# Optimization experiments

Hardware: AMD Instinct MI355X
Metric: run time of the kernel (lower is better)

The kernel has to match this reference:

```python
"""One inference step of a single-layer hybrid decoder trunk: a Griffin-style parallel-branch mixer block
with sandwich RMSNorm and adaLN conditioning, run on a prompt group and a sample group that share weights.

Branches (all read the same normalised, conditioned input h):
  A: chunked causal gMLP spatial gating, u * (tril(W_s) v_norm + b), 8 channel groups x 128 ch, chunks of 128.
  B: causal dilated sliding-window attention (LongNet mixture). Pattern g in (128,1),(512,4),(2048,16) uses
     8 heads of dim 64. Head slot j of each pattern attends the positions at distances 0, d, 2d, ..., window,
     with keys gathered by stride. The three slot-j outputs are combined, weighted by their softmax
     denominators. NoPE.
Each branch is gated by SiLU(own gate path), projected to D_MODEL, merged by per-channel sigmoid gates from h,
then passed through one output projection.

Inputs:
  x_prompt (BATCH, SEQ, D_MODEL), x_sample (DEC_BATCH, DEC_SEQ, D_MODEL)
  cache_kv_w128  (DEPTH, DEC_BATCH, min(128, PAST_LEN), 2, 8, 64)   last K/V rows of pattern (128,1)
  cache_kv_w512  (DEPTH, DEC_BATCH, min(512, PAST_LEN), 2, 8, 64)   pattern (512,4)
  cache_kv_w2048 (DEPTH, DEC_BATCH, min(2048, PAST_LEN), 2, 8, 64)  pattern (2048,16)
  c_prompt (BATCH, D_MODEL), c_sample (DEC_BATCH, D_MODEL), then the weights.
Outputs (tuple):
  y_prompt (BATCH, SEQ, D_MODEL), y_sample (DEC_BATCH, DEC_SEQ, D_MODEL),
  kv_w128_prompt (DEPTH, BATCH, min(128,SEQ), 2, 8, 64), kv_w512_prompt (DEPTH, BATCH, min(512,SEQ), 2, 8, 64),
  kv_w2048_prompt (DEPTH, BATCH, min(2048,SEQ), 2, 8, 64),
  kv_w128_sample (DEPTH, DEC_BATCH, DEC_SEQ, 2, 8, 64), kv_w512_sample (same), kv_w2048_sample (same),
  v_chunk_sample (DEPTH, DEC_BATCH, DEC_SEQ, 1024): normalised v rows of the newly opened gMLP chunk.
"""
import jax, jax.numpy as jnp
from jax import lax
import numpy as np

D_MODEL = 1024
BATCH = 8
SEQ = 2048
DEPTH = 1
DEC_BATCH = 32
DEC_SEQ = 8
PAST_LEN = 16384

CHUNK = 128
A_WIDTH = D_MODEL
A_GROUPS = 8
A_GROUP_DIM = A_WIDTH // A_GROUPS
HEAD_DIM = 64
B_SLOTS = 8
DILATED_PAIRS = ((128, 1), (512, 4), (2048, 16))
N_GROUPS_B = len(DILATED_PAIRS)
B_QKV = N_GROUPS_B * B_SLOTS * HEAD_DIM
B_OUT = B_SLOTS * HEAD_DIM
N_BRANCH = 2
IN_SIZES = (A_WIDTH, A_WIDTH, A_WIDTH, B_QKV, B_QKV, B_QKV, B_OUT, N_BRANCH * D_MODEL)
D_IN = sum(IN_SIZES)
SPLIT_IDX = tuple(int(i) for i in np.cumsum(IN_SIZES)[:-1])
EPS = 1e-6
NEG = -1e30


def _rmsnorm(x, g):
    x32 = x.astype(jnp.float32)
    y = x32 * lax.rsqrt(jnp.mean(x32 * x32, axis=-1, keepdims=True) + EPS)
    return (y * g.astype(jnp.float32)).astype(x.dtype)


def _layernorm(x, g, b):
    x32 = x.astype(jnp.float32)
    mu = jnp.mean(x32, axis=-1, keepdims=True)
    var = jnp.mean(jnp.square(x32 - mu), axis=-1, keepdims=True)
    y = (x32 - mu) * lax.rsqrt(var + EPS)
    return (y * g.astype(jnp.float32) + b.astype(jnp.float32)).astype(x.dtype)


def _dilated_prompt(q, k, v, window, dilation):
    """Causal dilated window attention over a full sequence.
    q, k, v: (B, S, H, Dh). Positions t = m*d + r are split into d strided subsequences. In each one the
    pattern becomes a causal band of n_back = window/d previous keys plus self. This band is computed with
    blocks of n_back queries attending their own block and the previous one.
    Returns unnormalised acc (B,S,H,Dh), running max m (B,S,H), denominator l (B,S,H)."""
    b, s, h, dh = q.shape
    n_back = window // dilation
    blk = n_back
    L = s // dilation
    nb = -(-L // blk)
    lp = nb * blk

    def to_phase(a):
        return a.reshape(b, L, dilation, h, dh).transpose(0, 2, 1, 3, 4)

    qp = jnp.pad(to_phase(q), ((0, 0), (0, 0), (0, lp - L), (0, 0), (0, 0)))
    pad_kv = ((0, 0), (0, 0), (blk, lp - L), (0, 0), (0, 0))
    kp = jnp.pad(to_phase(k), pad_kv)
    vp = jnp.pad(to_phase(v), pad_kv)

    def two_blocks(a):
        prev = a[:, :, :lp].reshape(b, dilation, nb, blk, h, dh)
        cur = a[:, :, blk:].reshape(b, dilation, nb, blk, h, dh)
        return jnp.concatenate([prev, cur], axis=3)

    kb, vb = two_blocks(kp), two_blocks(vp)
    qb = qp.reshape(b, dilation, nb, blk, h, dh)
    scores = jnp.einsum("bdnqhc,bdnkhc->bdnhqk", qb, kb).astype(jnp.float32) * (HEAD_DIM ** -0.5)
    qi = np.arange(lp).reshape(nb, blk, 1)
    ki = (np.arange(nb)[:, None, None] - 1) * blk + np.arange(2 * blk)[None, None, :]
    dist = qi - ki
    mask = (dist >= 0) & (dist <= n_back) & (ki >= 0)
    scores = jnp.where(mask[None, None, :, None], scores, NEG)
    m = jnp.max(scores, axis=-1)
    p = jnp.exp(scores - m[..., None])
    l = jnp.sum(p, axis=-1)
    acc = jnp.einsum("bdnhqk,bdnkhc->bdnqhc", p, vb.astype(jnp.float32))
    acc = acc.reshape(b, dilation, lp, h, dh)[:, :, :L].transpose(0, 2, 1, 3, 4).reshape(b, s, h, dh)

    def stat_back(a):
        a = a.transpose(0, 1, 2, 4, 3).reshape(b, dilation, lp, h)[:, :, :L]
        return a.transpose(0, 2, 1, 3).reshape(b, s, h)

    return acc, stat_back(m), stat_back(l)


def _dilated_sample(q, k, v, kv_cache, window, dilation):
    """New tokens read the window buffer plus themselves. Keys are gathered by stride.
    q, k, v: (Bd, T, H, Dh); kv_cache: (Bd, Lw, 2, H, Dh)."""
    lw = kv_cache.shape[1]
    t = q.shape[1]
    n_keys = window // dilation + 1
    k_all = jnp.concatenate([kv_cache[:, :, 0], k], axis=1)
    v_all = jnp.concatenate([kv_cache[:, :, 1], v], axis=1)
    idx = lw + np.arange(t)[:, None] - dilation * np.arange(n_keys)[None, :]
    valid = idx >= 0
    idx = np.maximum(idx, 0)
    kg = k_all[:, idx]
    vg = v_all[:, idx]
    scores = jnp.einsum("bthc,btkhc->bthk", q, kg).astype(jnp.float32) * (HEAD_DIM ** -0.5)
    scores = jnp.where(valid[None, :, None, :], scores, NEG)
    m = jnp.max(scores, axis=-1)
    p = jnp.exp(scores - m[..., None])
    l = jnp.sum(p, axis=-1)
    acc = jnp.einsum("bthk,btkhc->bthc", p, vg.astype(jnp.float32))
    return acc, m, l


def _layer(x, c, kv_caches, w_cond, b_cond, g_pre, w_in, ln_v_g, ln_v_b,
           w_spatial, b_spatial, w_proj_a, w_proj_b, w_out, g_post):
    bsz, s, _ = x.shape
    mod = jax.nn.silu(c) @ w_cond + b_cond
    shift, scale, gate = jnp.split(mod, 3, axis=-1)
    h = _rmsnorm(x, g_pre) * (1 + scale[:, None, :]) + shift[:, None, :]
    proj = h @ w_in
    u_a, v_a, z_a, q, k, v, z_b, gate_logits = jnp.split(proj, SPLIT_IDX, axis=-1)

    v_n = _layernorm(v_a, ln_v_g, ln_v_b)
    causal = np.tril(np.ones((CHUNK, CHUNK), dtype=bool))
    w_sp = jnp.where(causal[None], w_spatial, 0)
    if kv_caches is None:
        vg = v_n.reshape(bsz, s // CHUNK, CHUNK, A_GROUPS, A_GROUP_DIM)
        zs = jnp.einsum("gts,bnsgc->bntgc", w_sp, vg) + b_spatial.T[None, None, :, :, None]
    else:
        vg = v_n.reshape(bsz, s, A_GROUPS, A_GROUP_DIM)
        zs = jnp.einsum("gts,bsgc->btgc", w_sp[:, :s, :s], vg) + b_spatial[:, :s].T[None, :, :, None]
    y_a = u_a * zs.reshape(bsz, s, A_WIDTH) * jax.nn.silu(z_a)

    q = q.reshape(bsz, s, N_GROUPS_B, B_SLOTS, HEAD_DIM)
    k = k.reshape(bsz, s, N_GROUPS_B, B_SLOTS, HEAD_DIM)
    v = v.reshape(bsz, s, N_GROUPS_B, B_SLOTS, HEAD_DIM)
    accs, ms, ls, kv_rows = [], [], [], []
    for gi, (window, dilation) in enumerate(DILATED_PAIRS):
        qg, kg, vg_ = q[:, :, gi], k[:, :, gi], v[:, :, gi]
        if kv_caches is None:
            acc, m, l = _dilated_prompt(qg, kg, vg_, window, dilation)
            kv_rows.append(jnp.stack([kg, vg_], axis=2)[:, s - min(window, s):])
        else:
            acc, m, l = _dilated_sample(qg, kg, vg_, kv_caches[gi], window, dilation)
            kv_rows.append(jnp.stack([kg, vg_], axis=2))
        accs.append(acc)
        ms.append(m)
        ls.append(l)
    ms = jnp.stack(ms)
    m_all = jnp.max(ms, axis=0)
    wts = jnp.exp(ms - m_all)
    den = jnp.sum(wts * jnp.stack(ls), axis=0)
    attn = jnp.sum(wts[..., None] * jnp.stack(accs), axis=0) / den[..., None]
    y_b = attn.reshape(bsz, s, B_OUT).astype(x.dtype) * jax.nn.silu(z_b)

    g_a, g_b = jnp.split(jax.nn.sigmoid(gate_logits), 2, axis=-1)
    merged = g_a * (y_a @ w_proj_a) + g_b * (y_b @ w_proj_b)
    out = merged @ w_out
    x_new = x + gate[:, None, :] * _rmsnorm(out, g_post)
    return x_new, kv_rows, v_n


def setup_inputs(seed: int = 0) -> dict:
    key = jax.random.key(seed)
    ks = jax.random.split(key, 24)
    f32 = jnp.float32

    def nrm(k_, shape, scale=1.0):
        return jax.random.normal(k_, shape, f32) * scale

    def cache_shape(window):
        return (DEPTH, DEC_BATCH, min(window, PAST_LEN), 2, B_SLOTS, HEAD_DIM)

    return {
        "x_prompt": nrm(ks[0], (BATCH, SEQ, D_MODEL)),
        "x_sample": nrm(ks[1], (DEC_BATCH, DEC_SEQ, D_MODEL)),
        "cache_kv_w128": nrm(ks[2], cache_shape(DILATED_PAIRS[0][0])),
        "cache_kv_w512": nrm(ks[3], cache_shape(DILATED_PAIRS[1][0])),
        "cache_kv_w2048": nrm(ks[4], cache_shape(DILATED_PAIRS[2][0])),
        "c_prompt": nrm(ks[5], (BATCH, D_MODEL)),
        "c_sample": nrm(ks[6], (DEC_BATCH, D_MODEL)),
        "w_cond": nrm(ks[7], (DEPTH, D_MODEL, 3 * D_MODEL), D_MODEL ** -0.5),
        "b_cond": nrm(ks[8], (DEPTH, 3 * D_MODEL), 0.02),
        "g_pre": 1.0 + nrm(ks[9], (DEPTH, D_MODEL), 0.02),
        "w_in": nrm(ks[10], (DEPTH, D_MODEL, D_IN), D_MODEL ** -0.5),
        "ln_v_g": 1.0 + nrm(ks[11], (DEPTH, A_WIDTH), 0.02),
        "ln_v_b": nrm(ks[12], (DEPTH, A_WIDTH), 0.02),
        "w_spatial": nrm(ks[13], (DEPTH, A_GROUPS, CHUNK, CHUNK), CHUNK ** -0.5),
        "b_spatial": 1.0 + nrm(ks[14], (DEPTH, A_GROUPS, CHUNK), 0.02),
        "w_proj_a": nrm(ks[15], (DEPTH, A_WIDTH, D_MODEL), A_WIDTH ** -0.5),
        "w_proj_b": nrm(ks[16], (DEPTH, B_OUT, D_MODEL), B_OUT ** -0.5),
        "w_out": nrm(ks[17], (DEPTH, D_MODEL, D_MODEL), D_MODEL ** -0.5),
        "g_post": 1.0 + nrm(ks[18], (DEPTH, D_MODEL), 0.02),
    }


def reference(x_prompt, x_sample, cache_kv_w128, cache_kv_w512, cache_kv_w2048, c_prompt, c_sample,
              w_cond, b_cond, g_pre, w_in, ln_v_g, ln_v_b, w_spatial, b_spatial,
              w_proj_a, w_proj_b, w_out, g_post):
    caches = (cache_kv_w128, cache_kv_w512, cache_kv_w2048)
    y_p, y_s = x_prompt, x_sample
    kv_p = [[] for _ in DILATED_PAIRS]
    kv_s = [[] for _ in DILATED_PAIRS]
    v_rows = []
    for layer in range(DEPTH):
        params = (w_cond[layer], b_cond[layer], g_pre[layer], w_in[layer], ln_v_g[layer], ln_v_b[layer],
                  w_spatial[layer], b_spatial[layer], w_proj_a[layer], w_proj_b[layer], w_out[layer],
                  g_post[layer])
        y_p, rows_p, _ = _layer(y_p, c_prompt, None, *params)
        layer_caches = (caches[0][layer], caches[1][layer], caches[2][layer])
        y_s, rows_s, v_n_s = _layer(y_s, c_sample, layer_caches, *params)
        for gi in range(N_GROUPS_B):
            kv_p[gi].append(rows_p[gi])
            kv_s[gi].append(rows_s[gi])
        v_rows.append(v_n_s)
    return (y_p, y_s,
            jnp.stack(kv_p[0]), jnp.stack(kv_p[1]), jnp.stack(kv_p[2]),
            jnp.stack(kv_s[0]), jnp.stack(kv_s[1]), jnp.stack(kv_s[2]),
            jnp.stack(v_rows))
```

## Files before the change

### kernel.hip

```cpp
#include <hip/hip_runtime.h>
#include <hip/hip_cooperative_groups.h>
#include <cstdio>
#include <cstdint>
namespace cg = cooperative_groups;
namespace pg8 {
#define PG8_LAS __attribute__((address_space(3)))
typedef unsigned short bf16_t;
typedef short bf16x8 __attribute__((ext_vector_type(8)));
typedef float f32x4 __attribute__((ext_vector_type(4)));
typedef unsigned u32x4 __attribute__((ext_vector_type(4)));
constexpr int BM = 256, BK = 64, HALF = 128, HTB = HALF * BK * 2  , STAGE_BYTES = 8 * HTB, NXCD = 8, WGM = 8;

__host__ __device__ __forceinline__ int lds_byte(int r, int c) { const int st = (r >> 4) * 2 + (c >> 5), rr = r & 15, cc = c & 31, ob = rr * 64 + cc * 2; return st * 1024 + (ob ^ (((ob >> 9) & 1) << 5)); }
__host__ __device__ __forceinline__ void stage_rc(int b, int& R, int& C) { const int st = b / 1024, sb = b % 1024, swz = sb ^ (((sb >> 9) & 1) << 5); R = (st >> 1) * 16 + swz / 64; C = (st & 1) * 32 + (swz % 64) / 2; }
__host__ __device__ __forceinline__ int perm32(int rho) { const int n = rho >> 4, i = rho & 15; return 8 * (i >> 2) + 4 * n + (i & 3); }

struct Unit { int pm, pn; };
struct Gemm { const bf16_t* A; const bf16_t* Bt; int M, N, K; };

struct StaticOrder {
    int nM, nN, nwg, G, c;
    __host__ __device__ void init(int M, int N, int G_, int c_) { nM = M / BM; nN = N / BM; nwg = nM * nN; G = G_; c = c_; }
    __host__ __device__ bool next(int i, Unit& u) const {
        const long L = (long)i * G + c; if (L >= nwg) return false;
// ... 307 lines not shown
                        r[1] = (1.f + __expf(-fmaxf(bfhi(gb.x), -60.f))) * __builtin_amdgcn_rcpf(1.f + __expf(-bfhi(ga.x)));
                        r[2] = (1.f + __expf(-fmaxf(bflo(gb.y), -60.f))) * __builtin_amdgcn_rcpf(1.f + __expf(-bflo(ga.y)));
                        r[3] = (1.f + __expf(-fmaxf(bfhi(gb.y), -60.f))) * __builtin_amdgcn_rcpf(1.f + __expf(-bfhi(ga.y)));
                        acc[ai][bj][m][n] *= r;
                        __builtin_amdgcn_sched_barrier(0); }
                asm volatile("" ::: "memory"); }
    }
    __device__ __forceinline__ void operator()(const f32x4 (&acc)[2][2][4][2], const Unit& u, int wr, int wc, int fr, int fq) const {
        const int row0 = u.pm * BM + wr * 64 + fr; const int colt = u.pn * BM + wc * 32 + 8 * fq;
#pragma unroll
        for (int ai = 0; ai < 2; ++ai)
#pragma unroll
            for (int m = 0; m < 4; ++m) { const size_t row = (size_t)(row0 + ai * HALF + m * 16); const bf16_t* gp = P + row * DIN + C_GB + colt;
#pragma unroll
                for (int bj = 0; bj < 2; ++bj) { const u32x4 gw = *(const u32x4*)(gp + bj * HALF); const f32x4 a0 = acc[ai][bj][m][0], a1 = acc[ai][bj][m][1];
                    const float b[8] = {bflo(gw.x), bfhi(gw.x), bflo(gw.y), bfhi(gw.y), bflo(gw.z), bfhi(gw.z), bflo(gw.w), bfhi(gw.w)};
                    float o[8];
#pragma unroll
                    for (int e = 0; e < 8; ++e) o[e] = (e < 4 ? a0[e & 3] : a1[e & 3]) * __builtin_amdgcn_rcpf(1.f + __expf(-fmaxf(b[e], -60.f)));
                    u32x4 w; w.x = cvt_pk_bf16(o[0], o[1]); w.y = cvt_pk_bf16(o[2], o[3]); w.z = cvt_pk_bf16(o[4], o[5]); w.w = cvt_pk_bf16(o[6], o[7]);
                    *(u32x4*)(mrg + row * DM + colt + bj * HALF) = w; } }
    }
};
struct EpiF32 {
    static constexpr bool PERM = true, AFTER_DRAIN = false, HAS_MID = false; static constexpr int MID_T = -1;
    bf16_t* O;
    __device__ __forceinline__ void operator()(const f32x4 (&acc)[2][2][4][2], const Unit& u, int wr, int wc, int fr, int fq) const {
        const int row0 = u.pm * BM + wr * 64 + fr; const int colt = u.pn * BM + wc * 32 + 8 * fq;
#pragma unroll
        for (int ai = 0; ai < 2; ++ai)
#pragma unroll
            for (int m = 0; m < 4; ++m) { bf16_t* pp = O + (size_t)(row0 + ai * HALF + m * 16) * DM + colt;
#pragma unroll
                for (int bj = 0; bj < 2; ++bj) { const f32x4 v0 = acc[ai][bj][m][0], v1 = acc[ai][bj][m][1];
                    u32x4 w; w.x = cvt_pk_bf16(v0[0], v0[1]); w.y = cvt_pk_bf16(v0[2], v0[3]); w.z = cvt_pk_bf16(v1[0], v1[1]); w.w = cvt_pk_bf16(v1[2], v1[3]);
                    *(u32x4*)(pp + bj * HALF) = w; } }
    }
};
}

__device__ __forceinline__ void p0_transpose_item(const float* W, int K, int N, bf16* WT, int ldk, int koff, LAS float* scr, int item, int lane) {
    const int nblk = N / 32, kb = item / nblk, nb = item % nblk, k0 = 64 * kb, n0 = 32 * nb;
#pragma unroll
    for (int i = 0; i < 32; ++i) { const int kk = 2 * i + (lane >> 5); scr[kk * 33 + (lane & 31)] = W[(size_t)(k0 + kk) * N + n0 + (lane & 31)]; }
    LDS_WAIT(); asm volatile("" ::: "memory");
    const int c = lane & 7;
#pragma unroll
    for (int j = 0; j < 4; ++j) { const int n = (lane >> 3) + 8 * j; const LAS float* s = scr + (8 * c) * 33 + n;
        v4u o; o.x = pk2(s[0 * 33], s[1 * 33]); o.y = pk2(s[2 * 33], s[3 * 33]); o.z = pk2(s[4 * 33], s[5 * 33]); o.w = pk2(s[6 * 33], s[7 * 33]);
        *(GAS v4u*)(WT + (size_t)(n0 + n) * ldk + koff + k0 + 8 * c) = o; }
    LDS_WAIT(); asm volatile("" ::: "memory");
}
__device__ __forceinline__ void mod_task(int task, const float* cp, const float* cs, const float* Wc, const float* bc, float* MODP, LAS unsigned char* lds, int tid, int wave, int lane) {
    const int chunk = task >> 2, kq = task & 3;
    const int k0 = kq * 256 + wave * 32;
    float sc[40], acc[40];
#pragma unroll
    for (int r = 0; r < 40; ++r) { const float* crow = (r < 8) ? cp + r * 1024 : cs + (r - 8) * 1024; sc[r] = silu(crow[k0 + (lane & 31)]); acc[r] = 0.f; }
    const float* wp = Wc + (size_t)k0 * 3072 + chunk * 64 + lane;
#pragma unroll 8
    for (int kk = 0; kk < 32; ++kk) { const float wv = wp[(size_t)kk * 3072];
#pragma unroll
        for (int r = 0; r < 40; ++r) acc[r] += rdlane(sc[r], kk) * wv; }
    LAS float* red = (LAS float*)lds;
#pragma unroll
    for (int r = 0; r < 40; ++r) red[(wave * 40 + r) * 64 + lane] = acc[r];
    __syncthreads();
    for (int idx = tid; idx < 2560; idx += NTHR) { const int r = idx >> 6, cl = idx & 63; float s = 0.f;
#pragma unroll
        for (int w = 0; w < 8; ++w) s += red[(w * 40 + r) * 64 + cl];
        if (kq == 0) s += bc[chunk * 64 + cl];
        MODP[((size_t)kq * 40 + r) * 3072 + chunk * 64 + cl] = s; }
    __syncthreads();
}

typedef short s16x4 __attribute__((ext_vector_type(4)));
__device__ __forceinline__ s16x4 lds_tr(const LAS bf16* p) { return __builtin_bit_cast(s16x4, __builtin_amdgcn_ds_read_tr16_b64_v4i16((LAS s16x4*)p)); }
__device__ __forceinline__ void att_decode(int idx, int& g, int& b, int& h, int& d, int& n, int& r) {
    b = 7 - idx / 384; int rem = idx % 384; g = rem >> 7; rem &= 127; h = rem >> 4; const int sub = rem & 15;
    if (g == 0) { d = 1; n = sub; r = 0; } else if (g == 1) { d = 4; r = sub >> 2; n = sub & 3; } else { d = 16; r = sub; n = 0; }
}
__device__ __forceinline__ void att_prefetch(int idx, const bf16* PROJ, int tid, int wave, int lane, v4u (&kk)[4], v4u (&vv)[4], bf16x8& Q0, bf16x8& Q1) {
    int g, b, h, d, n, r; att_decode(idx, g, b, h, d, n, r);
    const int key = tid >> 1, half = tid & 1; const int m = 128 * (n - 1) + key;
    if (m >= 0) { const size_t row = (size_t)b * 2048 + (size_t)d * m + r; const bf16* src = PROJ + row * DIN + g * 512 + h * 64 + half * 32;
#pragma unroll
        for (int c = 0; c < 4; ++c) { kk[c] = *(const v4u*)(src + C_K + 8 * c); vv[c] = *(const v4u*)(src + C_VV + 8 * c); } }
    else {
#pragma unroll
        for (int c = 0; c < 4; ++c) { kk[c] = (v4u){0u, 0u, 0u, 0u}; vv[c] = (v4u){0u, 0u, 0u, 0u}; } }
    const int fr = lane & 15, fq = lane >> 4; const int i = 16 * wave + fr;
    const size_t rowq = (size_t)b * 2048 + (size_t)d * (128 * n + i) + r;
    const bf16* qsrc = PROJ + rowq * DIN + C_Q + g * 512 + h * 64 + 8 * fq;
    Q0 = *(const bf16x8*)qsrc; Q1 = *(const bf16x8*)(qsrc + 32);
}
__device__ __forceinline__ void att_compute(int idx, bf16* O3, float* ML, LAS unsigned char* lds, int wave, int lane, const bf16x8 Q0, const bf16x8 Q1) {
    int g, b, h, d, n, r; att_decode(idx, g, b, h, d, n, r);
    const LAS bf16* Ks = (const LAS bf16*)lds;
    const LAS bf16* Vs = (const LAS bf16*)(lds + 36864);
    const int fr = lane & 15, fq = lane >> 4;
    const int i = 16 * wave + fr;
    const size_t rowq = (size_t)b * 2048 + (size_t)d * (128 * n + i) + r;
    const int start = wave & ~1; const int lo = (n == 0) ? 8 : start;
    f32x4 S[10]; float mx = -1e30f;
#pragma unroll
    for (int p = 0; p < 10; ++p) { const int tile = start + p;
        if (tile >= lo) {
            const LAS bf16* kp = Ks + (tile * 16 + fr) * 72 + 8 * fq;
            const bf16x8 K0 = *(const LAS bf16x8*)kp, K1 = *(const LAS bf16x8*)(kp + 32);
            f32x4 s = (f32x4){0.f, 0.f, 0.f, 0.f};
            s = __builtin_amdgcn_mfma_f32_16x16x32_bf16(K0, Q0, s, 0, 0, 0); s = __builtin_amdgcn_mfma_f32_16x16x32_bf16(K1, Q1, s, 0, 0, 0);
#pragma unroll
            for (int e = 0; e < 4; ++e) { const int j = tile * 16 + 4 * fq + e; const bool valid = (j >= i) && (j <= i + 128); s[e] = valid ? s[e] * 0.125f : -1e30f; mx = fmaxf(mx, s[e]); }
            S[p] = s;
        } else S[p] = (f32x4){-1e30f, -1e30f, -1e30f, -1e30f};
    }
    mx = fmaxf(mx, __shfl_xor(mx, 16)); mx = fmaxf(mx, __shfl_xor(mx, 32));
    float l = 0.f;
#pragma unroll
    for (int p = 0; p < 10; ++p)
#pragma unroll
        for (int e = 0; e < 4; ++e) { const float ex = __expf(S[p][e] - mx); S[p][e] = ex; l += ex; }
    l += __shfl_xor(l, 16); l += __shfl_xor(l, 32);
    f32x4 O[4];
#pragma unroll
    for (int dt = 0; dt < 4; ++dt) O[dt] = (f32x4){0.f, 0.f, 0.f, 0.f};
#pragma unroll
    for (int pp = 0; pp < 5; ++pp) {
        if (start + 2 * pp >= lo) {
            v4u pw; pw.x = pk2(S[2 * pp][0], S[2 * pp][1]); pw.y = pk2(S[2 * pp][2], S[2 * pp][3]); pw.z = pk2(S[2 * pp + 1][0], S[2 * pp + 1][1]); pw.w = pk2(S[2 * pp + 1][2], S[2 * pp + 1][3]);
            const bf16x8 Pf = __builtin_bit_cast(bf16x8, pw);
            const LAS bf16* vbase = Vs + ((start + 2 * pp) * 16 + 4 * fq + (fr >> 2)) * 72 + 4 * (fr & 3);
#pragma unroll
            for (int dt = 0; dt < 4; ++dt) { const s16x4 va = lds_tr(vbase + 16 * dt), vb = lds_tr(vbase + 16 * 72 + 16 * dt);
                const bf16x8 Vf = (bf16x8){va[0], va[1], va[2], va[3], vb[0], vb[1], vb[2], vb[3]};
                O[dt] = __builtin_amdgcn_mfma_f32_16x16x32_bf16(Vf, Pf, O[dt], 0, 0, 0); }
        }
    }
    const float inv = 1.f / l;
    bf16* op = O3 + ((size_t)g * MT + rowq) * 512 + h * 64 + 4 * fq;
#pragma unroll
    for (int dt = 0; dt < 4; ++dt) { v2u w; w.x = pk2(O[dt][0] * inv, O[dt][1] * inv); w.y = pk2(O[dt][2] * inv, O[dt][3] * inv); *(v2u*)(op + 16 * dt) = w; }
    if (fq == 0) { float* mp = ML + (((size_t)g * MT + rowq) * 8 + h) * 2; *(f32x2*)mp = (f32x2){mx, l}; }
}

#define GM_PREFETCH(idx_) do { const int ci_ = 127 - ((idx_) >> 3), g_ = (idx_) & 7; const int r0_ = ci_ * 128; \
        st0 = ((const f32x4*)(VST + (size_t)(r0_ + s) * 32))[2 * cp]; st1 = ((const f32x4*)(VST + (size_t)(r0_ + s) * 32))[2 * cp + 1]; \
        const bf16* vp_ = PROJ + (size_t)(r0_ + s) * DIN + C_V + g_ * 128 + cp * 32; \
        _Pragma("unroll") for (int c = 0; c < 4; ++c) vraw[c] = *(const v4u*)(vp_ + 8 * c); \
        const bf16* up_ = PROJ + (size_t)(r0_ + t) * DIN + g_ * 128 + 4 * fq; \
        _Pragma("unroll") for (int ct = 0; ct < 8; ++ct) { uu[ct] = *(const v2u*)(up_ + C_U + 16 * ct); zz[ct] = *(const v2u*)(up_ + C_Z + 16 * ct); } } while (0)
__device__ __forceinline__ void gmlp_phase(int bx, int G, int n_items, const bf16* PROJ, const float* VST, const float* Wsp, const float* bsp, const float* lng, const float* lnb, bf16* YA,
                                           LAS unsigned char* lds, int tid, int wave, int lane) {
    LAS bf16* VN = (LAS bf16*)lds;
    LAS bf16* WS = (LAS bf16*)(lds + 34816);
    const int s = tid >> 2, cp = tid & 3;
    const int fr = lane & 15, fq = lane >> 4;
    const int t = 16 * wave + fr;
    int g_staged = -1;
    f32x4 st0, st1; v4u vraw[4]; v2u uu[8], zz[8];
    int it = bx;
    if (it < n_items) GM_PREFETCH(it);
    for (; it < n_items; it += G) {
        const int ci = 127 - (it >> 3), g = it & 7; const int row0 = ci * 128;
        if (g != g_staged) {
            const float* wp = Wsp + ((size_t)g * 128 + s) * 128 + cp * 32;
#pragma unroll
            for (int c = 0; c < 4; ++c) { const f32x4 a = ((const f32x4*)wp)[2 * c], b2 = ((const f32x4*)wp)[2 * c + 1]; const int s0 = cp * 32 + 8 * c;
                float v[8] = {a[0], a[1], a[2], a[3], b2[0], b2[1], b2[2], b2[3]};
#pragma unroll
                for (int e = 0; e < 8; ++e) v[e] = (s0 + e <= s) ? v[e] : 0.f;
                v4u w; w.x = pk2(v[0], v[1]); w.y = pk2(v[2], v[3]); w.z = pk2(v[4], v[5]); w.w = pk2(v[6], v[7]);
                *(LAS v4u*)(WS + s * 136 + s0) = w; }
            g_staged = g;
        }
        float sm = (st0[0] + st0[2]) + (st1[0] + st1[2]), sq = (st0[1] + st0[3]) + (st1[1] + st1[3]);
        sm += __shfl_xor(sm, 1); sm += __shfl_xor(sm, 2); sq += __shfl_xor(sq, 1); sq += __shfl_xor(sq, 2);
        const float mu = sm * (1.f / 1024.f); const float rstd = rsqrtf(sq * (1.f / 1024.f) - mu * mu + EPS);
#pragma unroll
        for (int c = 0; c < 4; ++c) { const v4u raw = vraw[c]; const int ch = g * 128 + cp * 32 + 8 * c;
            const f32x4 g0 = *(const f32x4*)(lng + ch), g1 = *(const f32x4*)(lng + ch + 4), b0 = *(const f32x4*)(lnb + ch), b1 = *(const f32x4*)(lnb + ch + 4);
            v4u w;
            w.x = pk2((bflo(raw.x) - mu) * rstd * g0[0] + b0[0], (bfhi(raw.x) - mu) * rstd * g0[1] + b0[1]);
            w.y = pk2((bflo(raw.y) - mu) * rstd * g0[2] + b0[2], (bfhi(raw.y) - mu) * rstd * g0[3] + b0[3]);
            w.z = pk2((bflo(raw.z) - mu) * rstd * g1[0] + b1[0], (bfhi(raw.z) - mu) * rstd * g1[1] + b1[1]);
            w.w = pk2((bflo(raw.w) - mu) * rstd * g1[2] + b1[2], (bfhi(raw.w) - mu) * rstd * g1[3] + b1[3]);
            *(LAS v4u*)(VN + s * 136 + cp * 32 + 8 * c) = w; }
        v2u cu[8], cz[8];
#pragma unroll
        for (int ct = 0; ct < 8; ++ct) { cu[ct] = uu[ct]; cz[ct] = zz[ct]; }
        __syncthreads();
        if (it + G < n_items) GM_PREFETCH(it + G);
        const int nks = (wave >> 1) + 1;
        f32x4 acc[8];
#pragma unroll
        for (int ct = 0; ct < 8; ++ct) acc[ct] = (f32x4){0.f, 0.f, 0.f, 0.f};
#pragma unroll
        for (int ks = 0; ks < 4; ++ks) {
            if (ks < nks) { const bf16x8 Wf = *(const LAS bf16x8*)(WS + t * 136 + 32 * ks + 8 * fq);
                const LAS bf16* vb = VN + (32 * ks + 8 * fq + (fr >> 2)) * 136 + 4 * (fr & 3);
#pragma unroll
                for (int ct = 0; ct < 8; ++ct) { const s16x4 va = lds_tr(vb + 16 * ct), vb2 = lds_tr(vb + 4 * 136 + 16 * ct);
                    const bf16x8 Vf = (bf16x8){va[0], va[1], va[2], va[3], vb2[0], vb2[1], vb2[2], vb2[3]};
                    acc[ct] = __builtin_amdgcn_mfma_f32_16x16x32_bf16(Vf, Wf, acc[ct], 0, 0, 0); } }
        }
        const float bs = bsp[g * 128 + t];
        bf16* yp = YA + ((size_t)row0 + t) * 1536 + g * 128 + 4 * fq;
#pragma unroll
        for (int ct = 0; ct < 8; ++ct) {
            const float y0 = bflo(cu[ct].x) * (acc[ct][0] + bs) * silu(bflo(cz[ct].x)), y1 = bfhi(cu[ct].x) * (acc[ct][1] + bs) * silu(bfhi(cz[ct].x));
            const float y2 = bflo(cu[ct].y) * (acc[ct][2] + bs) * silu(bflo(cz[ct].y)), y3 = bfhi(cu[ct].y) * (acc[ct][3] + bs) * silu(bfhi(cz[ct].y));
            v2u w; w.x = pk2(y0, y1); w.y = pk2(y2, y3); *(v2u*)(yp + 16 * ct) = w; }
        __syncthreads();
    }
}

__device__ __forceinline__ void gmlp_sample_item(int b, const bf16* PROJ, const float* VST, const float* Wsp, const float* bsp, const float* lng, const float* lnb, bf16* YA, float* out,
                                                 LAS unsigned char* lds, int tid, int wave, int lane) {
    const int r0 = MP + b * 8;
    LAS float* st = (LAS float*)lds;
    if (tid < 8) { const float* p = VST + (size_t)(r0 + tid) * 32; float s = 0.f, q = 0.f;
#pragma unroll
        for (int k = 0; k < 8; ++k) { const f32x4 a = ((const f32x4*)p)[k]; s += a[0] + a[2]; q += a[1] + a[3]; }
        const float mu = s * (1.f / 1024.f); const float var = q * (1.f / 1024.f) - mu * mu; st[2 * tid] = mu; st[2 * tid + 1] = rsqrtf(var + EPS); }
    __syncthreads();
    const int ch = 2 * tid, g = wave;
    const float lg0 = lng[ch], lg1 = lng[ch + 1], lb0 = lnb[ch], lb1 = lnb[ch + 1];
    float vn0[8], vn1[8];
#pragma unroll
    for (int s = 0; s < 8; ++s) { const unsigned raw = *(const unsigned*)(PROJ + (size_t)(r0 + s) * DIN + C_V + ch); const float mu = st[2 * s], rstd = st[2 * s + 1];
        vn0[s] = (bflo(raw) - mu) * rstd * lg0 + lb0; vn1[s] = (bfhi(raw) - mu) * rstd * lg1 + lb1;
        *(f32x2*)(out + O_VCH + (size_t)(b * 8 + s) * 1024 + ch) = (f32x2){vn0[s], vn1[s]}; }
#pragma unroll
    for (int t = 0; t < 8; ++t) { float z0 = bsp[g * 128 + t], z1 = z0;
#pragma unroll
        for (int s = 0; s < 8; ++s) if (s <= t) { const float w = Wsp[((size_t)g * 128 + t) * 128 + s]; z0 += w * vn0[s]; z1 += w * vn1[s]; }
        const unsigned uu = *(const unsigned*)(PROJ + (size_t)(r0 + t) * DIN + C_U + ch), zz = *(const unsigned*)(PROJ + (size_t)(r0 + t) * DIN + C_Z + ch);
        *(unsigned*)(YA + (size_t)(r0 + t) * 1536 + ch) = pk2(bflo(uu) * z0 * silu(bflo(zz)), bfhi(uu) * z1 * silu(bfhi(zz))); }
    __syncthreads();
}

__device__ __forceinline__ f32x4 sa_load(const bf16* PROJ, const float* cache, int b, int lw, int ix, int pcol, int ccol, bool maybe_new) {
    if (maybe_new && ix >= lw) { const v2u raw = *(const v2u*)(PROJ + (size_t)(MP + b * 8 + ix - lw) * DIN + pcol); return (f32x4){bflo(raw.x), bfhi(raw.x), bflo(raw.y), bfhi(raw.y)}; }
    const int ic = ix < lw ? ix : lw - 1;
    return *(const f32x4*)(cache + (size_t)ic * 1024 + ccol);
}
__device__ __forceinline__ void attn_sample_item(int idx, const bf16* PROJ, const float* c128, const float* c512, const float* c2048, bf16* O3, float* ML, int wave, int lane) {
    const int b = idx / 24; const int rem = idx - b * 24; const int g = rem >> 3, t = rem & 7; const int h = wave;
    const int lw = g == 0 ? 128 : (g == 1 ? 512 : 2048), d = g == 0 ? 1 : (g == 1 ? 4 : 16);
    const float* cache = (g == 0 ? c128 : (g == 1 ? c512 : c2048)) + (size_t)b * lw * 1024;
    const size_t rq = (size_t)MP + b * 8 + t;
    const int ks = lane >> 4, dq = lane & 15;
    const int hc = g * 512 + h * 64 + 4 * dq;
    const v2u qraw = *(const v2u*)(PROJ + rq * DIN + C_Q + hc);
    const float q0 = bflo(qraw.x) * 0.125f, q1 = bfhi(qraw.x) * 0.125f, q2 = bflo(qraw.y) * 0.125f, q3 = bfhi(qraw.y) * 0.125f;
    const float* kbase = cache + h * 64;
    const unsigned lo4 = 4u * (unsigned)dq;
    constexpr int NVA = 8;
    const int ixb = lw + t - d * ks;
    f32x4 kk[33], va[NVA];
#pragma unroll
    for (int it = 0; it < 33; ++it) { int ix = (it < 32 || ks == 0) ? ixb - 4 * d * it : lw + t - 128 * d; ix = ix < lw ? ix : lw - 1; kk[it] = *(const f32x4*)(kbase + ((unsigned)ix * 1024u + lo4)); }
#pragma unroll
    for (int it = 0; it < NVA; ++it) { int ix = ixb - 4 * d * it; ix = ix < lw ? ix : lw - 1; va[it] = *(const f32x4*)(kbase + ((unsigned)ix * 1024u + 512u + lo4)); }
#pragma unroll
    for (int it = 0; it < 2; ++it) { const int ix = ixb - 4 * d * it;
        if (ix >= lw) { const bf16* pr = PROJ + (size_t)(MP + b * 8 + ix - lw) * DIN + hc; const v2u rk = *(const v2u*)(pr + C_K), rv = *(const v2u*)(pr + C_VV);
            kk[it] = (f32x4){bflo(rk.x), bfhi(rk.x), bflo(rk.y), bfhi(rk.y)}; va[it] = (f32x4){bflo(rv.x), bfhi(rv.x), bflo(rv.y), bfhi(rv.y)}; } }
    float s[33]; float mx = -1e30f;
#pragma unroll
    for (int it = 0; it < 33; ++it) {
        float a = (kk[it][0] * q0 + kk[it][1] * q1) + (kk[it][2] * q2 + kk[it][3] * q3);
        a += __shfl_xor(a, 1); a += __shfl_xor(a, 2); a += __shfl_xor(a, 4); a += __shfl_xor(a, 8);
        s[it] = ((it < 32) || (ks == 0)) ? a : -1e30f; mx = fmaxf(mx, s[it]);
    }
    __builtin_amdgcn_sched_barrier(0);
    f32x4 vb[33 - NVA];
#pragma unroll
    for (int it = NVA; it < 33; ++it) { int ix = (it < 32 || ks == 0) ? ixb - 4 * d * it : lw + t - 128 * d; vb[it - NVA] = *(const f32x4*)(kbase + ((unsigned)ix * 1024u + 512u + lo4)); }
    mx = fmaxf(mx, __shfl_xor(mx, 16)); mx = fmaxf(mx, __shfl_xor(mx, 32));
    float l = 0.f;
#pragma unroll
    for (int it = 0; it < 33; ++it) { s[it] = __expf(s[it] - mx); l += s[it]; }
    l += __shfl_xor(l, 16); l += __shfl_xor(l, 32);
    f32x4 o = (f32x4){0.f, 0.f, 0.f, 0.f};
#pragma unroll
    for (int it = 0; it < NVA; ++it) o += va[it] * s[it];
#pragma unroll
    for (int it = NVA; it < 33; ++it) o += vb[it - NVA] * s[it];
#pragma unroll
    for (int e = 0; e < 4; ++e) { o[e] += __shfl_xor(o[e], 16); o[e] += __shfl_xor(o[e], 32); }
    const float inv = 1.f / l;
    if (ks == 0) { v2u w; w.x = pk2(o[0] * inv, o[1] * inv); w.y = pk2(o[2] * inv, o[3] * inv); *(v2u*)(O3 + ((size_t)g * MT + rq) * 512 + h * 64 + 4 * dq) = w; }
    if (lane == 0) { float* mp = ML + (((size_t)g * MT + rq) * 8 + h) * 2; mp[0] = mx; mp[1] = l; }
}
// ... 109 lines not shown
struct Args { const float* in[19]; float* out; unsigned char* ws; };
__global__ void __launch_bounds__(NTHR, 2) fwd_kernel(Args args) {
    extern __shared__ __attribute__((aligned(16))) unsigned char lds_raw[];
    cg::grid_group grid = cg::this_grid();
    LAS unsigned char* lds = (LAS unsigned char*)lds_raw;
    const int tid = threadIdx.x, lane = tid & 63, wave = __builtin_amdgcn_readfirstlane(tid >> 6);
    const int G = gridDim.x, bx = blockIdx.x;
    const int gw = bx * NWAVES + wave, NGW = G * NWAVES;
    const float* xp = args.in[0]; const float* xs = args.in[1];
    const float* c128 = args.in[2]; const float* c512 = args.in[3]; const float* c2048 = args.in[4];
    const float* cpr = args.in[5]; const float* csm = args.in[6]; const float* wcond = args.in[7]; const float* bcond = args.in[8]; const float* gpre = args.in[9];
    const float* win = args.in[10]; const float* lng = args.in[11]; const float* lnb = args.in[12]; const float* wsp = args.in[13]; const float* bsp = args.in[14];
    const float* wpa = args.in[15]; const float* wpb = args.in[16]; const float* wout = args.in[17]; const float* gpost = args.in[18];
    float* out = args.out; unsigned char* ws = args.ws;
    bf16* WIN_T = (bf16*)(ws + WS_WIN); bf16* WAB_T = (bf16*)(ws + WS_WPA); bf16* WOUT_T = (bf16*)(ws + WS_WOUT);
    float* MOD = (float*)(ws + WS_MOD); float* VST = (float*)(ws + WS_VST); float* ML = (float*)(ws + WS_ML);
    bf16* H = (bf16*)(ws + WS_H); bf16* YAB = (bf16*)(ws + WS_YA); bf16* MRG = (bf16*)(ws + WS_MRG); bf16* O3 = (bf16*)(ws + WS_O3);
    bf16* OUTB = (bf16*)(ws + WS_OUT); bf16* PROJ = (bf16*)(ws + WS_PROJ);

    unsigned* barw = (unsigned*)(ws + 16384);
    volatile LAS unsigned* bst = (volatile LAS unsigned*)(lds + 139264);
    if (tid < 2) bst[tid] = 0u;
    __syncthreads();
    const XcdBarrier xbar = xcd_barrier_post(barw, bst);
    if (args.ws == nullptr) grid.sync();
    if (bx < 192) mod_task(bx, cpr, csm, wcond, bcond, MOD, lds, tid, wave, lane);
    {
        LAS float* scr = (LAS float*)(lds + wave * 16384);
        constexpr int I_IN = (1024 / 64) * (DIN / 32), I_PA = (1024 / 64) * (1024 / 32), I_PB = (512 / 64) * (1024 / 32), I_OUT = I_PA;
        constexpr int NITEMS = I_IN + I_PA + I_PB + I_OUT;
        for (int it = gw; it < NITEMS; it += NGW) {
            int r = it;
            if (r < I_IN) { p0_transpose_item(win, 1024, DIN, WIN_T, 1024, 0, scr, r, lane); continue; } r -= I_IN;
            if (r < I_PA) { p0_transpose_item(wpa, 1024, 1024, WAB_T, 1536, 0, scr, r, lane); continue; } r -= I_PA;
            if (r < I_PB) { p0_transpose_item(wpb, 512, 1024, WAB_T, 1536, 1024, scr, r, lane); continue; } r -= I_PB;
            p0_transpose_item(wout, 1024, 1024, WOUT_T, 1024, 0, scr, r, lane);
        }
    }
    xcd_barrier(xbar);
    for (int rb = gw; rb < MT / 8; rb += NGW) {
        const int rowb = rb * 8;
        const float* mod = MOD + (rowb < MP ? (rowb >> 11) : 8 + ((rowb - MP) >> 3)) * 3072;
        f32x4 gs[4], sh[4];
#pragma unroll
        for (int j = 0; j < 4; ++j) { const int c = 4 * lane + 256 * j; f32x4 a = (f32x4){0.f, 0.f, 0.f, 0.f}, s2 = (f32x4){1.f, 1.f, 1.f, 1.f};
#pragma unroll
            for (int q = 0; q < 4; ++q) { a += *(const f32x4*)(mod + (size_t)q * 40 * 3072 + c); s2 += *(const f32x4*)(mod + (size_t)q * 40 * 3072 + 1024 + c); }
            sh[j] = a; gs[j] = s2 * *(const f32x4*)(gpre + c); }
        const float* xb = rowb < MP ? xp + (size_t)rowb * DM : xs + (size_t)(rowb - MP) * DM;
#pragma unroll 1
        for (int i0 = 0; i0 < 8; i0 += 4) {
            f32x4 v[4][4];
#pragma unroll
            for (int i = 0; i < 4; ++i)
#pragma unroll
                for (int j = 0; j < 4; ++j) v[i][j] = ((const f32x4*)(xb + (size_t)(i0 + i) * DM))[lane + 64 * j];
#pragma unroll
            for (int i = 0; i < 4; ++i) { float ss = 0.f;
#pragma unroll
                for (int j = 0; j < 4; ++j) ss += (v[i][j][0] * v[i][j][0] + v[i][j][1] * v[i][j][1]) + (v[i][j][2] * v[i][j][2] + v[i][j][3] * v[i][j][3]);
                const float rstd = rsqrtf(wave_sum(ss) * (1.f / DM) + EPS);
#pragma unroll
                for (int j = 0; j < 4; ++j) { const int c = 4 * lane + 256 * j; const f32x4 hh = v[i][j] * rstd * gs[j] + sh[j];
                    v2u w; w.x = pk2(hh[0], hh[1]); w.y = pk2(hh[2], hh[3]); *(v2u*)(H + (size_t)(rowb + i0 + i) * DM + c) = w; } } }
    }
    xcd_barrier(xbar);
    {
        if (bx < 160) sg_proj_task(bx, H, WIN_T, PROJ, out, VST, wave, lane);
        pg8::Gemm gm{H, WIN_T, MP, DIN, DM}; pg8::StaticOrder S; S.init(MP, DIN, G, bx);
        pg8::EpiProj E{PROJ, out, VST};
        pg8::gemm_phase<pg8::EpiProj, pg8::StaticOrder, true, true>(lds, gm, S, E);
    }
    xcd_barrier(xbar);
    {
        constexpr int N_ATT = 3072, N_GM = 1024, N_SA = 768, N_SG = 32;
        const bool sa_first = false;
        if (sa_first) {
            for (int it = bx; it < N_SA; it += G) attn_sample_item(it, PROJ, c128, c512, c2048, O3, ML, wave, lane);
        }
        {
            v4u kA[4], vA[4], kB[4], vB[4]; bf16x8 qA0, qA1, qB0, qB1;
            if (bx < N_ATT) att_prefetch(bx, PROJ, tid, wave, lane, kA, vA, qA0, qA1);
            if (bx + G < N_ATT) att_prefetch(bx + G, PROJ, tid, wave, lane, kB, vB, qB0, qB1);
            const int key = tid >> 1, half = tid & 1;
            LAS bf16* kdst = (LAS bf16*)lds + key * 72 + half * 32; LAS bf16* vdst = (LAS bf16*)(lds + 36864) + key * 72 + half * 32;
            for (int it = bx; it < N_ATT; it += 2 * G) {
                {
#pragma unroll
                    for (int c = 0; c < 4; ++c) { *(LAS v4u*)(kdst + 8 * c) = kA[c]; *(LAS v4u*)(vdst + 8 * c) = vA[c]; }
                    const bf16x8 Qc0 = qA0, Qc1 = qA1;
                    __syncthreads();
                    if (it + 2 * G < N_ATT) att_prefetch(it + 2 * G, PROJ, tid, wave, lane, kA, vA, qA0, qA1);
                    att_compute(it, O3, ML, lds, wave, lane, Qc0, Qc1);
                    __syncthreads();
                }
                if (it + G < N_ATT) {
#pragma unroll
                    for (int c = 0; c < 4; ++c) { *(LAS v4u*)(kdst + 8 * c) = kB[c]; *(LAS v4u*)(vdst + 8 * c) = vB[c]; }
                    const bf16x8 Qc0 = qB0, Qc1 = qB1;
                    __syncthreads();
                    if (it + 3 * G < N_ATT) att_prefetch(it + 3 * G, PROJ, tid, wave, lane, kB, vB, qB0, qB1);
                    att_compute(it + G, O3, ML, lds, wave, lane, Qc0, Qc1);
                    __syncthreads();
                }
            }
        }
        gmlp_phase(bx, G, N_GM, PROJ, VST, wsp, bsp, lng, lnb, YAB, lds, tid, wave, lane);
        if (!sa_first) {
            for (int it = bx; it < N_SA; it += G) attn_sample_item(it, PROJ, c128, c512, c2048, O3, ML, wave, lane);
        }
        for (int it = bx; it < N_SG; it += G) gmlp_sample_item(it, PROJ, VST, wsp, bsp, lng, lnb, YAB, out, lds, tid, wave, lane);
    }
    xcd_barrier(xbar);
    for (int row = gw; row < MT; row += NGW) {
        const int head = lane >> 3;
        float mg[3], lg[3];
#pragma unroll
        for (int g = 0; g < 3; ++g) { const f32x2 a = *(const f32x2*)(ML + (((size_t)g * MT + row) * 8 + head) * 2); mg[g] = a[0]; lg[g] = a[1]; }
        const float mm = fmaxf(fmaxf(mg[0], mg[1]), mg[2]);
        float wg[3]; float den = 0.f;
#pragma unroll
        for (int g = 0; g < 3; ++g) { wg[g] = __expf(mg[g] - mm) * lg[g]; den += wg[g]; }
        const float rden = 1.f / den;
        float o[8] = {0.f, 0.f, 0.f, 0.f, 0.f, 0.f, 0.f, 0.f};
#pragma unroll
        for (int g = 0; g < 3; ++g) { const v4u raw = *(const v4u*)(O3 + ((size_t)g * MT + row) * 512 + lane * 8); const float w = wg[g] * rden;
            o[0] += w * bflo(raw.x); o[1] += w * bfhi(raw.x); o[2] += w * bflo(raw.y); o[3] += w * bfhi(raw.y); o[4] += w * bflo(raw.z); o[5] += w * bfhi(raw.z); o[6] += w * bflo(raw.w); o[7] += w * bfhi(raw.w); }
        const v4u zr = *(const v4u*)(PROJ + (size_t)row * DIN + C_ZB + lane * 8);
        v4u w; w.x = pk2(o[0] * silu(bflo(zr.x)), o[1] * silu(bfhi(zr.x))); w.y = pk2(o[2] * silu(bflo(zr.y)), o[3] * silu(bfhi(zr.y)));
        w.z = pk2(o[4] * silu(bflo(zr.z)), o[5] * silu(bfhi(zr.z))); w.w = pk2(o[6] * silu(bflo(zr.w)), o[7] * silu(bfhi(zr.w)));
        *(v4u*)(YAB + (size_t)row * 1536 + 1024 + lane * 8) = w;
    }
    xcd_barrier(xbar);
    {
        for (int ts = bx; ts < 256; ts += G) sg_merge_task(ts, YAB, WAB_T, PROJ, MRG, lds, wave);
        pg8::Gemm gm{YAB, WAB_T, MP, DM, 1536}; pg8::StaticOrder S; S.init(MP, DM, G, bx);
        pg8::EpiMerge E{PROJ, MRG};
        pg8::gemm_phase<pg8::EpiMerge, pg8::StaticOrder, true, true>(lds, gm, S, E);
    }
    xcd_barrier(xbar);
    {
        for (int ts = bx; ts < 256; ts += G) sg_out_task(ts, MRG, WOUT_T, OUTB, lds, wave);
        pg8::Gemm gm{MRG, WOUT_T, MP, DM, DM}; pg8::StaticOrder S; S.init(MP, DM, G, bx);
        pg8::EpiF32 E{OUTB};
        pg8::gemm_phase<pg8::EpiF32, pg8::StaticOrder, true, true>(lds, gm, S, E);
    }
    xcd_barrier(xbar);
    for (int rb = gw; rb < MT / 8; rb += NGW) {
        const int rowb = rb * 8;
        const float* gate = MOD + (rowb < MP ? (rowb >> 11) : 8 + ((rowb - MP) >> 3)) * 3072 + 2048;
        f32x4 gt[4];
#pragma unroll
        for (int j = 0; j < 4; ++j) { const int c = 4 * lane + 256 * j; f32x4 a = (f32x4){0.f, 0.f, 0.f, 0.f};
#pragma unroll
            for (int q = 0; q < 4; ++q) a += *(const f32x4*)(gate + (size_t)q * 40 * 3072 + c);
            gt[j] = a * *(const f32x4*)(gpost + c); }
        const float* xb = rowb < MP ? xp + (size_t)rowb * DM : xs + (size_t)(rowb - MP) * DM;
#pragma unroll 1
        for (int i0 = 0; i0 < 8; i0 += 4) {
            v2u ov[4][4]; f32x4 xv[4][4];
#pragma unroll
            for (int i = 0; i < 4; ++i)
#pragma unroll
                for (int j = 0; j < 4; ++j) { ov[i][j] = ((const v2u*)(OUTB + (size_t)(rowb + i0 + i) * DM))[lane + 64 * j]; xv[i][j] = ((const f32x4*)(xb + (size_t)(i0 + i) * DM))[lane + 64 * j]; }
#pragma unroll
            for (int i = 0; i < 4; ++i) { f32x4 v[4]; float ss = 0.f;
#pragma unroll
                for (int j = 0; j < 4; ++j) { v[j] = (f32x4){bflo(ov[i][j].x), bfhi(ov[i][j].x), bflo(ov[i][j].y), bfhi(ov[i][j].y)}; ss += (v[j][0] * v[j][0] + v[j][1] * v[j][1]) + (v[j][2] * v[j][2] + v[j][3] * v[j][3]); }
                const float rstd = rsqrtf(wave_sum(ss) * (1.f / DM) + EPS);
#pragma unroll
                for (int j = 0; j < 4; ++j) { const int c = 4 * lane + 256 * j;
                    *(f32x4*)(out + (size_t)(rowb + i0 + i) * DM + c) = xv[i][j] + gt[j] * (v[j] * rstd); } } }
    }
}

extern "C" void kernel_launch(void* const* d_in, const int* in_sizes, int n_in, void* d_out, int out_size, void* d_ws, size_t ws_size, hipStream_t stream) {
    static int grid = 0;
    if (grid == 0) {
        if (n_in != 19 || (size_t)out_size != O_END || ws_size < WS_END) { fprintf(stderr, "kernel_launch: unexpected shapes: n_in %d out %d ws %zu\n", n_in, out_size, ws_size); grid = -1; return; }
        int dev = 0, cus = 0, per_cu = 0;
        if (hipGetDevice(&dev) != hipSuccess || hipDeviceGetAttribute(&cus, hipDeviceAttributeMultiprocessorCount, dev) != hipSuccess) { fprintf(stderr, "kernel_launch: device query failed\n"); grid = -1; return; }
// ... 15 lines not shown
```

Measured before the change: 814.1 us.

## Coalesce attention K/V and gMLP u/z/v global loads via LDS staging

Attention K/V prefetch is remapped so consecutive threads read consecutive 16-byte chunks of a key row (8 threads per row), instead of each thread reading half a row. The gMLP phase now loads u, z and v in the same row-contiguous pattern, stages u/z and per-row LayerNorm stats in LDS, and writes the gated output back through LDS with coalesced 16-byte global stores. This cuts scattered narrow global accesses, at the cost of extra LDS usage (about 140 KB) and two more block barriers per gMLP item.

New measurement: 787.2 us. 1.03x faster.

```diff
diff --git a/kernel.hip b/kernel.hip
--- a/kernel.hip
+++ b/kernel.hip
@@ -413,13 +413,11 @@
 }
 __device__ __forceinline__ void att_prefetch(int idx, const bf16* PROJ, int tid, int wave, int lane, v4u (&kk)[4], v4u (&vv)[4], bf16x8& Q0, bf16x8& Q1) {
     int g, b, h, d, n, r; att_decode(idx, g, b, h, d, n, r);
-    const int key = tid >> 1, half = tid & 1; const int m = 128 * (n - 1) + key;
-    if (m >= 0) { const size_t row = (size_t)b * 2048 + (size_t)d * m + r; const bf16* src = PROJ + row * DIN + g * 512 + h * 64 + half * 32;
-#pragma unroll
-        for (int c = 0; c < 4; ++c) { kk[c] = *(const v4u*)(src + C_K + 8 * c); vv[c] = *(const v4u*)(src + C_VV + 8 * c); } }
-    else {
-#pragma unroll
-        for (int c = 0; c < 4; ++c) { kk[c] = (v4u){0u, 0u, 0u, 0u}; vv[c] = (v4u){0u, 0u, 0u, 0u}; } }
+#pragma unroll
+    for (int c = 0; c < 4; ++c) { const int f = c * 512 + tid; const int key = f >> 3, chunk = f & 7; const int m = 128 * (n - 1) + key;
+        if (m >= 0) { const size_t row = (size_t)b * 2048 + (size_t)d * m + r; const bf16* src = PROJ + row * DIN + g * 512 + h * 64 + chunk * 8;
+            kk[c] = *(const v4u*)(src + C_K); vv[c] = *(const v4u*)(src + C_VV); }
+        else { kk[c] = (v4u){0u, 0u, 0u, 0u}; vv[c] = (v4u){0u, 0u, 0u, 0u}; } }
     const int fr = lane & 15, fq = lane >> 4; const int i = 16 * wave + fr;
     const size_t rowq = (size_t)b * 2048 + (size_t)d * (128 * n + i) + r;
     const bf16* qsrc = PROJ + rowq * DIN + C_Q + g * 512 + h * 64 + 8 * fq;
@@ -477,19 +475,22 @@
 
 #define GM_PREFETCH(idx_) do { const int ci_ = 127 - ((idx_) >> 3), g_ = (idx_) & 7; const int r0_ = ci_ * 128; \
         st0 = ((const f32x4*)(VST + (size_t)(r0_ + s) * 32))[2 * cp]; st1 = ((const f32x4*)(VST + (size_t)(r0_ + s) * 32))[2 * cp + 1]; \
-        const bf16* vp_ = PROJ + (size_t)(r0_ + s) * DIN + C_V + g_ * 128 + cp * 32; \
-        _Pragma("unroll") for (int c = 0; c < 4; ++c) vraw[c] = *(const v4u*)(vp_ + 8 * c); \
-        const bf16* up_ = PROJ + (size_t)(r0_ + t) * DIN + g_ * 128 + 4 * fq; \
-        _Pragma("unroll") for (int ct = 0; ct < 8; ++ct) { uu[ct] = *(const v2u*)(up_ + C_U + 16 * ct); zz[ct] = *(const v2u*)(up_ + C_Z + 16 * ct); } } while (0)
+        _Pragma("unroll") for (int c = 0; c < 4; ++c) { const bf16* p_ = PROJ + (size_t)(r0_ + 32 * c + prow) * DIN + g_ * 128 + piece * 8; \
+            vraw[c] = *(const v4u*)(p_ + C_V); uraw[c] = *(const v4u*)(p_ + C_U); zraw[c] = *(const v4u*)(p_ + C_Z); } } while (0)
 __device__ __forceinline__ void gmlp_phase(int bx, int G, int n_items, const bf16* PROJ, const float* VST, const float* Wsp, const float* bsp, const float* lng, const float* lnb, bf16* YA,
                                            LAS unsigned char* lds, int tid, int wave, int lane) {
     LAS bf16* VN = (LAS bf16*)lds;
     LAS bf16* WS = (LAS bf16*)(lds + 34816);
+    LAS bf16* UY = (LAS bf16*)(lds + 69632);
+    LAS bf16* ZZ = (LAS bf16*)(lds + 104448);
+    LAS f32x2* ST = (LAS f32x2*)(lds + 139280);
     const int s = tid >> 2, cp = tid & 3;
+    const int prow = tid >> 4, piece = tid & 15;
     const int fr = lane & 15, fq = lane >> 4;
     const int t = 16 * wave + fr;
     int g_staged = -1;
-    f32x4 st0, st1; v4u vraw[4]; v2u uu[8], zz[8];
+    f32x4 st0, st1; v4u vraw[4], uraw[4], zraw[4];
+    f32x4 lg0, lg1, lb0, lb1;
     int it = bx;
     if (it < n_items) GM_PREFETCH(it);
     for (; it < n_items; it += G) {
@@ -503,23 +504,25 @@
                 for (int e = 0; e < 8; ++e) v[e] = (s0 + e <= s) ? v[e] : 0.f;
                 v4u w; w.x = pk2(v[0], v[1]); w.y = pk2(v[2], v[3]); w.z = pk2(v[4], v[5]); w.w = pk2(v[6], v[7]);
                 *(LAS v4u*)(WS + s * 136 + s0) = w; }
+            const int ch = g * 128 + piece * 8;
+            lg0 = *(const f32x4*)(lng + ch); lg1 = *(const f32x4*)(lng + ch + 4); lb0 = *(const f32x4*)(lnb + ch); lb1 = *(const f32x4*)(lnb + ch + 4);
             g_staged = g;
         }
         float sm = (st0[0] + st0[2]) + (st1[0] + st1[2]), sq = (st0[1] + st0[3]) + (st1[1] + st1[3]);
         sm += __shfl_xor(sm, 1); sm += __shfl_xor(sm, 2); sq += __shfl_xor(sq, 1); sq += __shfl_xor(sq, 2);
-        const float mu = sm * (1.f / 1024.f); const float rstd = rsqrtf(sq * (1.f / 1024.f) - mu * mu + EPS);
-#pragma unroll
-        for (int c = 0; c < 4; ++c) { const v4u raw = vraw[c]; const int ch = g * 128 + cp * 32 + 8 * c;
-            const f32x4 g0 = *(const f32x4*)(lng + ch), g1 = *(const f32x4*)(lng + ch + 4), b0 = *(const f32x4*)(lnb + ch), b1 = *(const f32x4*)(lnb + ch + 4);
+        const float mu_s = sm * (1.f / 1024.f);
+        if (cp == 0) ST[s] = (f32x2){mu_s, rsqrtf(sq * (1.f / 1024.f) - mu_s * mu_s + EPS)};
+#pragma unroll
+        for (int c = 0; c < 4; ++c) { *(LAS v4u*)(UY + (32 * c + prow) * 136 + piece * 8) = uraw[c]; *(LAS v4u*)(ZZ + (32 * c + prow) * 136 + piece * 8) = zraw[c]; }
+        __syncthreads();
+#pragma unroll
+        for (int c = 0; c < 4; ++c) { const v4u raw = vraw[c]; const f32x2 mr = ST[32 * c + prow]; const float mu = mr[0], rstd = mr[1];
             v4u w;
-            w.x = pk2((bflo(raw.x) - mu) * rstd * g0[0] + b0[0], (bfhi(raw.x) - mu) * rstd * g0[1] + b0[1]);
-            w.y = pk2((bflo(raw.y) - mu) * rstd * g0[2] + b0[2], (bfhi(raw.y) - mu) * rstd * g0[3] + b0[3]);
-            w.z = pk2((bflo(raw.z) - mu) * rstd * g1[0] + b1[0], (bfhi(raw.z) - mu) * rstd * g1[1] + b1[1]);
-            w.w = pk2((bflo(raw.w) - mu) * rstd * g1[2] + b1[2], (bfhi(raw.w) - mu) * rstd * g1[3] + b1[3]);
-            *(LAS v4u*)(VN + s * 136 + cp * 32 + 8 * c) = w; }
-        v2u cu[8], cz[8];
-#pragma unroll
-        for (int ct = 0; ct < 8; ++ct) { cu[ct] = uu[ct]; cz[ct] = zz[ct]; }
+            w.x = pk2((bflo(raw.x) - mu) * rstd * lg0[0] + lb0[0], (bfhi(raw.x) - mu) * rstd * lg0[1] + lb0[1]);
+            w.y = pk2((bflo(raw.y) - mu) * rstd * lg0[2] + lb0[2], (bfhi(raw.y) - mu) * rstd * lg0[3] + lb0[3]);
+            w.z = pk2((bflo(raw.z) - mu) * rstd * lg1[0] + lb1[0], (bfhi(raw.z) - mu) * rstd * lg1[1] + lb1[1]);
+            w.w = pk2((bflo(raw.w) - mu) * rstd * lg1[2] + lb1[2], (bfhi(raw.w) - mu) * rstd * lg1[3] + lb1[3]);
+            *(LAS v4u*)(VN + (32 * c + prow) * 136 + piece * 8) = w; }
         __syncthreads();
         if (it + G < n_items) GM_PREFETCH(it + G);
         const int nks = (wave >> 1) + 1;
@@ -536,12 +539,14 @@
                     acc[ct] = __builtin_amdgcn_mfma_f32_16x16x32_bf16(Vf, Wf, acc[ct], 0, 0, 0); } }
         }
         const float bs = bsp[g * 128 + t];
-        bf16* yp = YA + ((size_t)row0 + t) * 1536 + g * 128 + 4 * fq;
-#pragma unroll
-        for (int ct = 0; ct < 8; ++ct) {
-            const float y0 = bflo(cu[ct].x) * (acc[ct][0] + bs) * silu(bflo(cz[ct].x)), y1 = bfhi(cu[ct].x) * (acc[ct][1] + bs) * silu(bfhi(cz[ct].x));
-            const float y2 = bflo(cu[ct].y) * (acc[ct][2] + bs) * silu(bflo(cz[ct].y)), y3 = bfhi(cu[ct].y) * (acc[ct][3] + bs) * silu(bfhi(cz[ct].y));
-            v2u w; w.x = pk2(y0, y1); w.y = pk2(y2, y3); *(v2u*)(yp + 16 * ct) = w; }
+#pragma unroll
+        for (int ct = 0; ct < 8; ++ct) { LAS v2u* up = (LAS v2u*)(UY + t * 136 + 16 * ct + 4 * fq); const v2u uu = *up, zz = *(const LAS v2u*)(ZZ + t * 136 + 16 * ct + 4 * fq);
+            const float y0 = bflo(uu.x) * (acc[ct][0] + bs) * silu(bflo(zz.x)), y1 = bfhi(uu.x) * (acc[ct][1] + bs) * silu(bfhi(zz.x));
+            const float y2 = bflo(uu.y) * (acc[ct][2] + bs) * silu(bflo(zz.y)), y3 = bfhi(uu.y) * (acc[ct][3] + bs) * silu(bfhi(zz.y));
+            v2u w; w.x = pk2(y0, y1); w.y = pk2(y2, y3); *up = w; }
+        __syncthreads();
+#pragma unroll
+        for (int c = 0; c < 4; ++c) *(v4u*)(YA + ((size_t)row0 + 32 * c + prow) * 1536 + g * 128 + piece * 8) = *(const LAS v4u*)(UY + (32 * c + prow) * 136 + piece * 8);
         __syncthreads();
     }
 }
@@ -817,12 +822,11 @@
             v4u kA[4], vA[4], kB[4], vB[4]; bf16x8 qA0, qA1, qB0, qB1;
             if (bx < N_ATT) att_prefetch(bx, PROJ, tid, wave, lane, kA, vA, qA0, qA1);
             if (bx + G < N_ATT) att_prefetch(bx + G, PROJ, tid, wave, lane, kB, vB, qB0, qB1);
-            const int key = tid >> 1, half = tid & 1;
-            LAS bf16* kdst = (LAS bf16*)lds + key * 72 + half * 32; LAS bf16* vdst = (LAS bf16*)(lds + 36864) + key * 72 + half * 32;
+            LAS bf16* kdst = (LAS bf16*)lds + (tid >> 3) * 72 + (tid & 7) * 8; LAS bf16* vdst = (LAS bf16*)(lds + 36864) + (tid >> 3) * 72 + (tid & 7) * 8;
             for (int it = bx; it < N_ATT; it += 2 * G) {
                 {
 #pragma unroll
-                    for (int c = 0; c < 4; ++c) { *(LAS v4u*)(kdst + 8 * c) = kA[c]; *(LAS v4u*)(vdst + 8 * c) = vA[c]; }
+                    for (int c = 0; c < 4; ++c) { *(LAS v4u*)(kdst + c * 64 * 72) = kA[c]; *(LAS v4u*)(vdst + c * 64 * 72) = vA[c]; }
                     const bf16x8 Qc0 = qA0, Qc1 = qA1;
                     __syncthreads();
                     if (it + 2 * G < N_ATT) att_prefetch(it + 2 * G, PROJ, tid, wave, lane, kA, vA, qA0, qA1);
@@ -831,7 +835,7 @@
                 }
                 if (it + G < N_ATT) {
 #pragma unroll
-                    for (int c = 0; c < 4; ++c) { *(LAS v4u*)(kdst + 8 * c) = kB[c]; *(LAS v4u*)(vdst + 8 * c) = vB[c]; }
+                    for (int c = 0; c < 4; ++c) { *(LAS v4u*)(kdst + c * 64 * 72) = kB[c]; *(LAS v4u*)(vdst + c * 64 * 72) = vB[c]; }
                     const bf16x8 Qc0 = qB0, Qc1 = qB1;
                     __syncthreads();
                     if (it + 3 * G < N_ATT) att_prefetch(it + 3 * G, PROJ, tid, wave, lane, kB, vB, qB0, qB1);
```
